# Kernel optimization log

Measured on AMD Instinct MI355X. Metric: run time of the kernel, lower is better.

Reference implementation:

```python
import math
import jax, jax.numpy as jnp
from jax import lax
import numpy as np

D_MODEL = 2048
BATCH = 16
SEQ = 256
DEPTH = 4
DEC_BATCH = 2
DEC_SEQ = 4096
PAST_LEN = 256

GRID_W = 64
NA_HEADS = 8
NA_DIM = 128
NA_WIN_R = 8
NA_WIN_C = 16
SG_GROUPS = 4
SG_DIM = 128
SG_CHUNK = 128
DF_HEADS = 4
DF_QK = 64
DF_V = 128
ROPE_THETA = 10000.0
NA_WIDTH = NA_HEADS * NA_DIM
SG_WIDTH = SG_GROUPS * SG_DIM
DF_WIDTH = DF_HEADS * DF_V
MIX_WIDTH = NA_WIDTH + SG_WIDTH + DF_WIDTH
IN_WIDTH = 3 * NA_WIDTH + 2 * SG_WIDTH + 4 * DF_HEADS * DF_QK + DF_WIDTH
PK_HEADS = 8
PK_QDIM = 256
PK_NKEYS = 128
PK_TOPK = 16
PK_EXPERTS = PK_NKEYS * PK_NKEYS
PK_TOKEN_BLOCK = 128
ATTN_BLOCK = 128
DN_ALPHA = (2 * DEPTH) ** 0.25
DN_BETA = (8 * DEPTH) ** -0.25
LN_EPS = 1e-5
RMS_EPS = 1e-6


def _layernorm(x, g, b):
    xf = x.astype(jnp.float32)
    mu = jnp.mean(xf, -1, keepdims=True)
    var = jnp.mean(jnp.square(xf - mu), -1, keepdims=True)
    return ((xf - mu) * lax.rsqrt(var + LN_EPS) * g.astype(jnp.float32) + b.astype(jnp.float32)).astype(x.dtype)


def _rmsnorm(x, g):
    xf = x.astype(jnp.float32)
    return (xf * lax.rsqrt(jnp.mean(xf * xf, -1, keepdims=True) + RMS_EPS) * g.astype(jnp.float32)).astype(x.dtype)


def _heads(a, n):
    B, T, _ = a.shape
    return a.reshape(B, T, n, -1).transpose(0, 2, 1, 3)


def _merge(o):
    B, H, T, d = o.shape
    return o.transpose(0, 2, 1, 3).reshape(B, T, H * d)


def _project(h, w_in_l):
    widths = [NA_WIDTH] * 3 + [SG_WIDTH] * 2 + [DF_HEADS * DF_QK] * 4 + [DF_WIDTH]
    cuts = np.cumsum(widths)[:-1].tolist()
    return jnp.split(h @ w_in_l, cuts, axis=-1)


def _axial_rope(n_tokens, dim, dtype):
    t = jnp.arange(n_tokens)
    row = (t // GRID_W).astype(jnp.float32)
    col = (t % GRID_W).astype(jnp.float32)
    n_freq = dim // 4
    inv = 1.0 / (ROPE_THETA ** (jnp.arange(n_freq, dtype=jnp.float32) / n_freq))
    ang = jnp.concatenate([row[:, None] * inv, col[:, None] * inv], -1)
    return jnp.cos(ang).astype(dtype), jnp.sin(ang).astype(dtype)


def _apply_rope(x, cos, sin):
    x1, x2 = jnp.split(x, 2, -1)
    return jnp.concatenate([x1 * cos - x2 * sin, x1 * sin + x2 * cos], -1)


def _sweep_queries(fn, qs):
    B, H, T, _ = qs[0].shape
    nb = T // ATTN_BLOCK
    blocks = tuple(q.reshape(B, H, nb, ATTN_BLOCK, q.shape[-1]).transpose(2, 0, 1, 3, 4) for q in qs)
    out = lax.map(lambda blk: fn(*blk), blocks)
    return out.transpose(1, 2, 0, 3, 4).reshape(B, H, T, out.shape[-1])


def _softmax_attn(q, k, v):
    scale = q.shape[-1] ** -0.5
    def blk(qb):
        s = jnp.einsum('bhqd,bhkd->bhqk', qb, k).astype(jnp.float32) * scale
        p = jax.nn.softmax(s, -1).astype(v.dtype)
        return jnp.einsum('bhqk,bhkd->bhqd', p, v)
    return _sweep_queries(blk, (q,))


def _diff_lambda(lp, lam_init):
    lf = lp.astype(jnp.float32)
    return jnp.exp(jnp.sum(lf[0] * lf[1])) - jnp.exp(jnp.sum(lf[2] * lf[3])) + lam_init


def _diff_attn(q1, q2, k1, k2, v, lam):
    scale = DF_QK ** -0.5
    def blk(a, b):
        p1 = jax.nn.softmax(jnp.einsum('bhqd,bhkd->bhqk', a, k1).astype(jnp.float32) * scale, -1)
        p2 = jax.nn.softmax(jnp.einsum('bhqd,bhkd->bhqk', b, k2).astype(jnp.float32) * scale, -1)
        return jnp.einsum('bhqk,bhkd->bhqd', (p1 - lam * p2).astype(v.dtype), v)
    return _sweep_queries(blk, (q1, q2))


def _neighbourhood_attn(q, k, v, k_ctx, v_ctx, rpb):
    B, H, T, d = q.shape
    rows = T // GRID_W
    wr = min(NA_WIN_R, rows)
    wc = NA_WIN_C
    scale = d ** -0.5
    qg = q.reshape(B, H, rows, GRID_W, d)
    kg = k.reshape(B, H, rows, GRID_W, d)
    vg = v.reshape(B, H, rows, GRID_W, d)
    cols = jnp.arange(GRID_W)
    col_start = jnp.clip(cols - wc // 2, 0, GRID_W - wc)
    col_idx = col_start[:, None] + jnp.arange(wc)[None, :]
    dc = col_idx - cols[:, None] + (NA_WIN_C - 1)

    def row_step(r):
        r0 = jnp.clip(r - wr // 2, 0, rows - wr)
        kb = lax.dynamic_slice_in_dim(kg, r0, wr, axis=2)
        vb = lax.dynamic_slice_in_dim(vg, r0, wr, axis=2)
        kw = jnp.take(kb, col_idx, axis=3)
        vw = jnp.take(vb, col_idx, axis=3)
        qr = lax.dynamic_index_in_dim(qg, r, axis=2, keepdims=False)
        dr = r0 + jnp.arange(wr) - r + (NA_WIN_R - 1)
        bias = rpb[:, dr[:, None, None], dc[None, :, :]].transpose(0, 2, 1, 3)
        s_loc = jnp.einsum('bhqd,bhrqjd->bhqrj', qr, kw).astype(jnp.float32) * scale + bias[None].astype(jnp.float32)
        s_ctx = jnp.einsum('bhqd,bhkd->bhqk', qr, k_ctx).astype(jnp.float32) * scale
        s = jnp.concatenate([s_loc.reshape(B, H, GRID_W, wr * wc), s_ctx], -1)
        p = jax.nn.softmax(s, -1).astype(v.dtype)
        p_loc = p[..., :wr * wc].reshape(B, H, GRID_W, wr, wc)
        p_ctx = p[..., wr * wc:]
        return jnp.einsum('bhqrj,bhrqjd->bhqd', p_loc, vw) + jnp.einsum('bhqk,bhkd->bhqd', p_ctx, v_ctx)

    out = lax.map(row_step, jnp.arange(rows))
    return out.transpose(1, 2, 0, 3, 4).reshape(B, H, T, d)


def _spatial_gate(u, v, ln_g, ln_b, w_s, b_s):
    B, T, _ = u.shape
    n = T // SG_CHUNK
    vn = _layernorm(v, ln_g, ln_b).reshape(B, n, SG_CHUNK, SG_GROUPS, SG_DIM)
    mixed = jnp.einsum('gpq,bnqgc->bnpgc', w_s, vn) + b_s.T[None, None, :, :, None]
    return u * mixed.reshape(B, T, SG_WIDTH)


def _mix_out(oa, ob, oc, subln_g, lam_init, w_out_l):
    oc = _rmsnorm(oc, subln_g) * (1.0 - lam_init)
    return jnp.concatenate([_merge(oa), ob, _merge(oc)], -1) @ w_out_l


def _mix_context(h, w_in_l, sg_ln_g_l, sg_ln_b_l, sg_w_l, sg_b_l, lam, subln_g, lam_init, w_out_l):
    qa, ka, va, u, v, q1, q2, k1, k2, vc = _project(h, w_in_l)
    qa, ka, va = (_heads(t, NA_HEADS) for t in (qa, ka, va))
    q1, q2, k1, k2, vc = (_heads(t, DF_HEADS) for t in (q1, q2, k1, k2, vc))
    oa = _softmax_attn(qa, ka, va)
    ob = _spatial_gate(u, v, sg_ln_g_l, sg_ln_b_l, sg_w_l, sg_b_l)
    oc = _diff_attn(q1, q2, k1, k2, vc, lam)
    return _mix_out(oa, ob, oc, subln_g, lam_init, w_out_l), (ka, va, k1, k2, vc)


def _mix_latent(h, caches, rpb, w_in_l, sg_ln_g_l, sg_ln_b_l, sg_w_l, sg_b_l, lam, subln_g, lam_init, w_out_l):
    ka_c, va_c, k1_c, k2_c, v_c = caches
    qa, ka, va, u, v, q1, q2, k1, k2, vc = _project(h, w_in_l)
    qa, ka, va = (_heads(t, NA_HEADS) for t in (qa, ka, va))
    cos, sin = _axial_rope(h.shape[1], DF_QK, h.dtype)
    q1, q2, k1, k2 = (_apply_rope(_heads(t, DF_HEADS), cos, sin) for t in (q1, q2, k1, k2))
    vc = _heads(vc, DF_HEADS)
    oa = _neighbourhood_attn(qa, ka, va, ka_c, va_c, rpb)
    ob = _spatial_gate(u, v, sg_ln_g_l, sg_ln_b_l, sg_w_l, sg_b_l)
    oc = _diff_attn(q1, q2, jnp.concatenate([k1, k1_c], 2), jnp.concatenate([k2, k2_c], 2),
                    jnp.concatenate([vc, v_c], 2), lam)
    return _mix_out(oa, ob, oc, subln_g, lam_init, w_out_l), ()


def _peer(x, w_q, sub_keys, u_tab, v_tab):
    B, T, D = x.shape
    n = B * T
    xt = x.reshape(n, D)
    q = (xt @ w_q).reshape(n, PK_HEADS, 2, PK_QDIM // 2)
    s = jnp.einsum('nhad,hakd->nhak', q, sub_keys).astype(jnp.float32)
    sv, si = lax.top_k(s, PK_TOPK)
    cand = sv[:, :, 0, :, None] + sv[:, :, 1, None, :]
    cand_idx = si[:, :, 0, :, None] * PK_NKEYS + si[:, :, 1, None, :]
    best, pos = lax.top_k(cand.reshape(n, PK_HEADS, PK_TOPK * PK_TOPK), PK_TOPK)
    idx = jnp.take_along_axis(cand_idx.reshape(n, PK_HEADS, PK_TOPK * PK_TOPK), pos, -1)
    g = jax.nn.softmax(best, -1).astype(x.dtype)
    nb = n // PK_TOKEN_BLOCK
    hk = PK_HEADS * PK_TOPK

    def blk(args):
        xb, ib, gb = args
        ue = jnp.take(u_tab, ib, axis=0)
        act = jax.nn.gelu(jnp.einsum('nkd,nd->nk', ue, xb), approximate=False)
        ve = jnp.take(v_tab, ib, axis=0)
        return jnp.einsum('nk,nkd->nd', gb * act, ve)

    out = lax.map(blk, (xt.reshape(nb, PK_TOKEN_BLOCK, D), idx.reshape(nb, PK_TOKEN_BLOCK, hk),
                        g.reshape(nb, PK_TOKEN_BLOCK, hk)))
    return out.reshape(B, T, D)


def _trunk_layer(x, cond, mix_fn, w_mod_l, b_mod_l, ln_g_l, ln_b_l, peer_w):
    mod = jax.nn.silu(cond) @ w_mod_l + b_mod_l
    sh1, sc1, g1, sh2, sc2, g2 = (m[..., None, :] for m in jnp.split(mod, 6, -1))
    y, ctx_tensors = mix_fn(x * (1 + sc1) + sh1)
    x = _layernorm(DN_ALPHA * x + g1 * y, ln_g_l[0], ln_b_l[0])
    y = _peer(x * (1 + sc2) + sh2, *peer_w)
    x = _layernorm(DN_ALPHA * x + g2 * y, ln_g_l[1], ln_b_l[1])
    return x, ctx_tensors


def setup_inputs(seed: int = 0) -> dict:
    key = jax.random.key(seed)
    ks = jax.random.split(key, 32)
    def nrm(k, shape, s=1.0):
        return jax.random.normal(k, shape, jnp.float32) * s
    L = PAST_LEN
    return {
        'x_prompt': nrm(ks[0], (BATCH, SEQ, D_MODEL)),
        'x_sample': nrm(ks[1], (DEC_BATCH, DEC_SEQ, D_MODEL)),
        'cache_na_k': nrm(ks[2], (DEC_BATCH, DEPTH, NA_HEADS, L, NA_DIM)),
        'cache_na_v': nrm(ks[3], (DEC_BATCH, DEPTH, NA_HEADS, L, NA_DIM)),
        'cache_df_k1': nrm(ks[4], (DEC_BATCH, DEPTH, DF_HEADS, L, DF_QK)),
        'cache_df_k2': nrm(ks[5], (DEC_BATCH, DEPTH, DF_HEADS, L, DF_QK)),
        'cache_df_v': nrm(ks[6], (DEC_BATCH, DEPTH, DF_HEADS, L, DF_V)),
        'c': nrm(ks[7], (DEC_BATCH, D_MODEL)),
        'c_ctx': nrm(ks[8], (D_MODEL,)),
        'w_mod': nrm(ks[9], (DEPTH, D_MODEL, 6 * D_MODEL), 0.5 * D_MODEL ** -0.5),
        'b_mod': nrm(ks[10], (DEPTH, 6 * D_MODEL), 0.02),
        'w_in': nrm(ks[11], (DEPTH, D_MODEL, IN_WIDTH), D_MODEL ** -0.5),
        'na_rpb': nrm(ks[12], (DEPTH, NA_HEADS, 2 * NA_WIN_R - 1, 2 * NA_WIN_C - 1), 0.05),
        'sg_ln_g': 1.0 + nrm(ks[13], (DEPTH, SG_WIDTH), 0.02),
        'sg_ln_b': nrm(ks[14], (DEPTH, SG_WIDTH), 0.02),
        'sg_w': nrm(ks[15], (DEPTH, SG_GROUPS, SG_CHUNK, SG_CHUNK), SG_CHUNK ** -0.5),
# ... rest of the reference not shown
```

## Files before the change

### kernel.hip

```cpp
#include <hip/hip_runtime.h>
#include <stdint.h>
#include <stdio.h>

#ifndef MEGA
#define MEGA 1
#endif
#ifndef PROBE_DUP
#define PROBE_DUP 0
#endif

typedef unsigned short bf16_t;
typedef short bf16x8 __attribute__((ext_vector_type(8)));
typedef float f32x4 __attribute__((ext_vector_type(4)));
typedef float f32x2 __attribute__((ext_vector_type(2)));
typedef unsigned u32x4 __attribute__((ext_vector_type(4)));
typedef unsigned u32x2 __attribute__((ext_vector_type(2)));
typedef __bf16 bf2_t __attribute__((ext_vector_type(2)));
typedef short s16x4 __attribute__((ext_vector_type(4)));
#define LAS __attribute__((address_space(3)))

constexpr int D = 2048;
constexpr int NP = 4096;
constexpr int NS = 8192;
constexpr int NT = NP + NS;
// ... 653 lines not shown
#pragma unroll
                            for (int n = 0; n < 2; ++n) *(f32x4*)(rp + (wc * 32 + n * 16 + 4 * fq) * 4) = acc[ai][hb][m][n];
                        }
                    }
                __syncthreads();
                const int r0 = (tid >> 6) * 32 + ((tid & 63) >> 5), c4 = tid & 31;
                float* dst = hd == 64 ? ob + (((size_t)b * DEPTH + l) * 4 + 2 * hb + (c4 >> 4)) * 256 * 64 + (c4 & 15) * 4
                                      : ob + (((size_t)b * DEPTH + l) * nh + hbase + hb) * 256 * 128 + c4 * 4;
#pragma unroll 1
                for (int h2 = 0; h2 < 2; ++h2) {
                    f32x4 v[8];
#pragma unroll
                    for (int i = 0; i < 8; ++i) v[i] = *(const f32x4*)(img + (r0 + 16 * h2 + 2 * i) * EPI_RS + c4 * 16);
#pragma unroll
                    for (int i = 0; i < 8; ++i) __builtin_nontemporal_store(v[i], (f32x4*)(dst + (size_t)(r0 + 16 * h2 + 2 * i) * hd));
                }
                __syncthreads();
            }
        }
    }
};
struct EpiF32 {
    float* C; int ldc;
    __device__ __forceinline__ void operator()(const f32x4 (&acc)[2][2][4][2], int brow, int bcol, int wr, int wc, int fr, int fq, char*, int) const {
#pragma unroll
        for (int ai = 0; ai < 2; ++ai)
#pragma unroll
            for (int m = 0; m < 4; ++m) {
                float* rp = C + (size_t)(brow + ai * HALF + wr * 64 + m * 16 + fr) * ldc + bcol + wc * 32 + 4 * fq;
#pragma unroll
                for (int bj = 0; bj < 2; ++bj)
#pragma unroll
                    for (int n = 0; n < 2; ++n) *(f32x4*)(rp + bj * HALF + n * 16) = acc[ai][bj][m][n];
            }
    }
};
struct EpiBf16 {
    bf16_t* C; int ldc;
    __device__ __forceinline__ void operator()(const f32x4 (&acc)[2][2][4][2], int brow, int bcol, int wr, int wc, int fr, int fq, char* img, int tid) const {
#pragma unroll
        for (int ai = 0; ai < 2; ++ai)
#pragma unroll
            for (int m = 0; m < 4; ++m) {
                char* rp = img + (ai * HALF + wr * 64 + m * 16 + fr) * EPI_RS + (wc * 32 + 4 * fq) * 2;
#pragma unroll
                for (int bj = 0; bj < 2; ++bj)
#pragma unroll
                    for (int n = 0; n < 2; ++n) {
                        const f32x4 v = acc[ai][bj][m][n];
                        u32x2 o; o[0] = pack_bf2(v[0], v[1]); o[1] = pack_bf2(v[2], v[3]);
                        *(u32x2*)(rp + (bj * HALF + n * 16) * 2) = o;
                    }
            }
        epi_flush_bf16(img, C + (size_t)brow * ldc + bcol, ldc, tid);
    }
};

template <class Epi>
__device__ __forceinline__ void gemm_phase(const bf16_t* A, const bf16_t* Bt, int M, int N, char* smem, const Epi& epi, int tid) {
    const int nM = M / BM, nN = N / BM;
    const __amdgpu_buffer_rsrc_t rA = __builtin_amdgcn_make_buffer_rsrc((void*)A, 0, M * D * 2, 0x00020000);
    const __amdgpu_buffer_rsrc_t rB = __builtin_amdgcn_make_buffer_rsrc((void*)Bt, 0, N * D * 2, 0x00020000);
    for (int i = 0;; ++i) {
        int pm, pn;
        if (!tile_of(i, nM, nN, pm, pn)) break;
        gemm_tile(rA, rB, pm * BM, pn * BM, (bf16_t*)smem, epi, tid);
        __syncthreads();
    }
}

struct AttnArgs {
    const bf16_t* q[2]; int ldq;
    const bf16_t* k[2][2]; const bf16_t* v[2];
    int ldk[2], ldv[2], nt[2];
    bf16_t* o;
    float scale_l2;
    const float* rpb; int r, r0;
    float lam, oml; const float* subg;
};
constexpr int VSTR = 288;
constexpr int ATT_GROUP_LDS = 40960;

template <int NMAP, int DQK, bool NA, bool SHARE>
__device__ __forceinline__ void attn_group(const AttnArgs& a, char* lds, int gtid, int ltid) {
    constexpr int NTH = SHARE ? 512 : 256;
    constexpr int TK = 64;
    constexpr int NSUB = TK / 64;
    constexpr int KSTR = DQK * 2;
    constexpr int KCH = DQK / 8;
    constexpr int KPT = NMAP * TK * KCH / NTH;
    constexpr int VPT = TK * 16 / NTH;
    constexpr int NS_ = DQK / 32;
    constexpr bool DB = SHARE;
    constexpr int BUFSZ = NMAP * TK * KSTR + TK * VSTR;
    char* Kt = lds;
    char* Vt = lds + NMAP * TK * KSTR;
    float* rpbl = (float*)(lds + BUFSZ);
    const int lane = gtid & 63, wg = gtid >> 6, fr = lane & 15, fq = lane >> 4;

    if (NA) { for (int i = gtid; i < 465; i += 256) rpbl[i] = a.rpb[i] * LOG2E; }

    bf16x8 Qf[NMAP][NS_];
#pragma unroll
    for (int mp = 0; mp < NMAP; ++mp)
#pragma unroll
        for (int s = 0; s < NS_; ++s)
            Qf[mp][s] = *(const bf16x8*)(a.q[mp] + (size_t)(wg * 16 + fr) * a.ldq + 32 * s + 8 * fq);

    f32x4 O[NMAP][8];
    float mrun[NMAP], lrun[NMAP];
#pragma unroll
    for (int mp = 0; mp < NMAP; ++mp) {
        mrun[mp] = -1e30f; lrun[mp] = 0.f;
#pragma unroll
        for (int c = 0; c < 8; ++c) O[mp][c] = (f32x4){0.f, 0.f, 0.f, 0.f};
    }

    const int T = (a.nt[0] + a.nt[1]) / NSUB;
    const int T0 = a.nt[0] / NSUB;
    int na_lo = 0, na_hi = 63;
    if (NA) { int lo = 16 * wg - 8; lo = lo < 0 ? 0 : (lo > 48 ? 48 : lo); int hi = 16 * wg + 7; hi = (hi < 0 ? 0 : (hi > 48 ? 48 : hi)) + 15; na_lo = lo; na_hi = hi; }
    u32x4 kreg[KPT], vreg[VPT];
    auto issue = [&](int t) {
        const bool s1 = t >= T0;
        const int tt = s1 ? t - T0 : t;
        const bf16_t* k0p = s1 ? a.k[1][0] : a.k[0][0];
        const bf16_t* k1p = s1 ? a.k[1][1] : a.k[0][1];
        const bf16_t* vp = s1 ? a.v[1] : a.v[0];
        const int ldk = s1 ? a.ldk[1] : a.ldk[0], ldv = s1 ? a.ldv[1] : a.ldv[0];
#pragma unroll
        for (int i = 0; i < KPT; ++i) {
            const int idx = ltid + NTH * i, mp = idx / (TK * KCH), rem = idx % (TK * KCH), row = rem / KCH, ch = rem % KCH;
            kreg[i] = *(const u32x4*)((NMAP == 2 && mp ? k1p : k0p) + (size_t)(tt * TK + row) * ldk + ch * 8);
        }
#pragma unroll
        for (int i = 0; i < VPT; ++i) {
            const int idx = ltid + NTH * i, row = idx >> 4, ch = idx & 15;
            vreg[i] = *(const u32x4*)(vp + (size_t)(tt * TK + row) * ldv + ch * 8);
        }
    };
    auto stash = [&](int buf) {
        char* Kb = lds + buf * BUFSZ; char* Vb = Kb + NMAP * TK * KSTR;
#pragma unroll
        for (int i = 0; i < KPT; ++i) {
            const int idx = ltid + NTH * i, mp = idx / (TK * KCH), rem = idx % (TK * KCH), row = rem / KCH, ch = rem % KCH;
            *(u32x4*)(Kb + (mp * TK + row) * KSTR + ((ch ^ (DQK == 64 ? ((row >> 1) & 7) : (row & 15))) * 16)) = kreg[i];
        }
#pragma unroll
        for (int i = 0; i < VPT; ++i) {
            const int idx = ltid + NTH * i, row = idx >> 4, ch = idx & 15;
            *(u32x4*)(Vb + row * VSTR + ch * 16) = vreg[i];
        }
    };
    const bool defer = DB && (ltid >> 8) != 0;
    const char* VB_ = Vt; const char* Vprev = Vt;
    bf16x8 Pf[NMAP][2];
            const int qq = (lane & 15) >> 2, pp = lane & 3;
            bf16x8 vfp[2][2][2];
#define VREAD(buf, cb) _Pragma("unroll") for (int c2 = 0; c2 < 2; ++c2) _Pragma("unroll") for (int ks = 0; ks < 2; ++ks) { \
                const char* base = VB_ + (32 * ks + 4 * fq + qq) * VSTR + (16 * ((cb) * 2 + c2) + 4 * pp) * 2; \
                const s16x4 v0 = __builtin_amdgcn_ds_read_tr16_b64_v4i16((LAS s16x4*)base); \
                const s16x4 v1 = __builtin_amdgcn_ds_read_tr16_b64_v4i16((LAS s16x4*)(base + 16 * VSTR)); \
                vfp[buf][c2][ks] = __builtin_shufflevector(v0, v1, 0, 1, 2, 3, 4, 5, 6, 7); }
#if PROBE_DUP == 40
#define VMMA(buf, cb) _Pragma("unroll") for (int c2 = 0; c2 < 2; ++c2) _Pragma("unroll") for (int ks = 0; ks < 2; ++ks) _Pragma("unroll") for (int mp = 0; mp < NMAP; ++mp) { \
                O[mp][(cb) * 2 + c2] = __builtin_amdgcn_mfma_f32_16x16x32_bf16(vfp[buf][c2][ks], Pf[mp][ks], O[mp][(cb) * 2 + c2], 0, 0, 0); \
                O[mp][(cb) * 2 + c2] = __builtin_amdgcn_mfma_f32_16x16x32_bf16(vfp[buf][c2][ks], Pf[mp][ks], O[mp][(cb) * 2 + c2], 0, 0, 0); }
#else
#define VMMA(buf, cb) _Pragma("unroll") for (int c2 = 0; c2 < 2; ++c2) _Pragma("unroll") for (int ks = 0; ks < 2; ++ks) _Pragma("unroll") for (int mp = 0; mp < NMAP; ++mp) \
                O[mp][(cb) * 2 + c2] = __builtin_amdgcn_mfma_f32_16x16x32_bf16(vfp[buf][c2][ks], Pf[mp][ks], O[mp][(cb) * 2 + c2], 0, 0, 0);
#endif
#define PV_REST __builtin_amdgcn_sched_barrier(0); VREAD(1, 1) __builtin_amdgcn_sched_barrier(0); VMMA(0, 0) __builtin_amdgcn_sched_barrier(0); VREAD(0, 2) \
                __builtin_amdgcn_sched_barrier(0); VMMA(1, 1) __builtin_amdgcn_sched_barrier(0); VREAD(1, 3) __builtin_amdgcn_sched_barrier(0); VMMA(0, 2) VMMA(1, 3)
    issue(0);
    if (DB) { stash(0); __syncthreads(); if (1 < T) issue(1); }
    int bcur = 0;
    for (int t = 0; t < T; ++t) {
        if (!DB) {
            __syncthreads();
            stash(0);
            __syncthreads();
            if (t + 1 < T) issue(t + 1);
        } else {
            Kt = lds + bcur * BUFSZ; Vt = Kt + NMAP * TK * KSTR;
        }

        const bool masked = NA && t < T0;
#pragma unroll
        for (int sub = 0; sub < NSUB; ++sub) {
            const char* Ks = Kt + sub * 64 * KSTR;
            const char* Vs = Vt + sub * 64 * VSTR;
            if (defer && t > 0) { VB_ = Vprev; VREAD(0, 0) PV_REST __builtin_amdgcn_sched_barrier(0); }
            f32x4 S[NMAP][4];
#pragma unroll
            for (int mp = 0; mp < NMAP; ++mp) {
                bf16x8 kfr[4][NS_];
#pragma unroll
                for (int kt = 0; kt < 4; ++kt)
#pragma unroll
                    for (int s = 0; s < NS_; ++s)
                        kfr[kt][s] = *(const bf16x8*)(Ks + (mp * TK + 16 * kt + fr) * KSTR + (((4 * s + fq) ^ (DQK == 64 ? (fr >> 1) : fr)) * 16));
                __builtin_amdgcn_sched_barrier(0);
#pragma unroll
                for (int kt = 0; kt < 4; ++kt) {
                    f32x4 sacc = (f32x4){0.f, 0.f, 0.f, 0.f};
                    const bool live = !masked || (16 * kt + 15 >= na_lo && 16 * kt <= na_hi);
                    if (live) {
#pragma unroll
                        for (int s = 0; s < NS_; ++s) sacc = __builtin_amdgcn_mfma_f32_16x16x32_bf16(kfr[kt][s], Qf[mp][s], sacc, 0, 0, 0);
                    }
                    S[mp][kt] = sacc;
                }
            }
            if (!defer) { VB_ = Vs; VREAD(0, 0) }
            __builtin_amdgcn_sched_barrier(0);
#pragma unroll
            for (int mp = 0; mp < NMAP; ++mp) {
                float tmax = -1e30f;
                if (NA && masked) {
#pragma unroll
                    for (int kt = 0; kt < 4; ++kt)
#pragma unroll
                        for (int j = 0; j < 4; ++j) {
                            const int cc = 16 * kt + 4 * fq + j, c = wg * 16 + fr;
                            int cs = c - 8; cs = cs < 0 ? 0 : (cs > 48 ? 48 : cs);
                            const bool ok = (cc >= cs) && (cc < cs + 16);
                            const int dr = a.r0 + t - a.r + 7, dc = cc - c + 15;
                            const float sv = ok ? S[mp][kt][j] * a.scale_l2 + rpbl[dr * 31 + (ok ? dc : 0)] : -__builtin_inff();
                            S[mp][kt][j] = sv;
                            tmax = fmaxf(tmax, sv);
                        }
                } else {
                    float rmax = -1e30f;
#pragma unroll
                    for (int kt = 0; kt < 4; ++kt) rmax = fmaxf(rmax, fmaxf(fmaxf(S[mp][kt][0], S[mp][kt][1]), fmaxf(S[mp][kt][2], S[mp][kt][3])));
                    tmax = rmax * a.scale_l2;
                }
                tmax = fmaxf(tmax, __shfl_xor(tmax, 16));
                tmax = fmaxf(tmax, __shfl_xor(tmax, 32));
                const bool rebase = !__all(tmax - mrun[mp] <= 8.0f);
                const float mnew = rebase ? fmaxf(mrun[mp], tmax) : mrun[mp];
                const float alpha = rebase ? __builtin_amdgcn_exp2f(mrun[mp] - mnew) : 1.0f;
                mrun[mp] = mnew;
                float ls = 0.f;
                if (NA && masked) {
#pragma unroll
                    for (int kt = 0; kt < 4; ++kt)
#pragma unroll
                        for (int j = 0; j < 4; ++j) { const float pe = __builtin_amdgcn_exp2f(S[mp][kt][j] - mnew); S[mp][kt][j] = pe; ls += pe; }
                } else {
#pragma unroll
                    for (int kt = 0; kt < 4; ++kt)
#pragma unroll
#if PROBE_DUP == 41
                        for (int j = 0; j < 4; ++j) { float xin = __builtin_fmaf(S[mp][kt][j], a.scale_l2, -mnew); const float pe = __builtin_amdgcn_exp2f(xin); asm volatile("" : "+v"(xin));
                            const float pe2 = __builtin_amdgcn_exp2f(xin); const float pe3 = __builtin_amdgcn_exp2f(xin * 0.5f); S[mp][kt][j] = pe; ls += pe + 0.0f * (pe2 + pe3); }
#else
                        for (int j = 0; j < 4; ++j) { const float pe = __builtin_amdgcn_exp2f(__builtin_fmaf(S[mp][kt][j], a.scale_l2, -mnew)); S[mp][kt][j] = pe; ls += pe; }
#endif
                }
                lrun[mp] = lrun[mp] * alpha + ls;
                if (rebase) {
#pragma unroll
                    for (int c = 0; c < 8; ++c) O[mp][c] *= alpha;
                }
#pragma unroll
                for (int ks = 0; ks < 2; ++ks) {
                    u32x4 w;
#if PROBE_DUP == 40
#define PH_ 0.5f *
#else
#define PH_
#endif
                    w[0] = pack_bf2(PH_ S[mp][2 * ks][0], PH_ S[mp][2 * ks][1]); w[1] = pack_bf2(PH_ S[mp][2 * ks][2], PH_ S[mp][2 * ks][3]);
                    w[2] = pack_bf2(PH_ S[mp][2 * ks + 1][0], PH_ S[mp][2 * ks + 1][1]); w[3] = pack_bf2(PH_ S[mp][2 * ks + 1][2], PH_ S[mp][2 * ks + 1][3]);
#undef PH_
                    Pf[mp][ks] = *(bf16x8*)&w;
                }
            }
            if (!defer) { PV_REST }
            Vprev = Vs;
        }
        if (DB) {
            const int bnext = bcur == 2 ? 0 : bcur + 1;
            if (t + 1 < T) stash(bnext);
            __syncthreads();
            if (t + 2 < T) issue(t + 2);
            bcur = bnext;
        }
    }
    if (defer) { VB_ = Vprev; VREAD(0, 0) PV_REST }
#undef PV_REST
#undef VREAD
#undef VMMA
    float inv[NMAP];
#pragma unroll
    for (int mp = 0; mp < NMAP; ++mp) {
        float l = lrun[mp]; l += __shfl_xor(l, 16); l += __shfl_xor(l, 32); inv[mp] = 1.0f / l;
    }
    bf16_t* orow = a.o + (size_t)(wg * 16 + fr) * D;
    if (NMAP == 1) {
#pragma unroll
        for (int c = 0; c < 8; ++c) {
            const f32x4 v = O[0][c] * inv[0];
            u32x2 o; o[0] = pack_bf2(v[0], v[1]); o[1] = pack_bf2(v[2], v[3]);
            *(u32x2*)(orow + 16 * c + 4 * fq) = o;
        }
    } else {
        f32x4 d[8]; float ss = 0.f;
#pragma unroll
        for (int c = 0; c < 8; ++c) {
            d[c] = O[0][c] * inv[0] - a.lam * (O[NMAP - 1][c] * inv[NMAP - 1]);
            ss += d[c][0] * d[c][0] + d[c][1] * d[c][1] + d[c][2] * d[c][2] + d[c][3] * d[c][3];
        }
        ss += __shfl_xor(ss, 16); ss += __shfl_xor(ss, 32);
        const float rn = rsqrtf(ss * (1.0f / 128.0f) + 1e-6f) * a.oml;
#pragma unroll
        for (int c = 0; c < 8; ++c) {
            const f32x4 g = *(const f32x4*)(a.subg + 16 * c + 4 * fq);
            const f32x4 v = d[c] * rn * g;
            u32x2 o; o[0] = pack_bf2(v[0], v[1]); o[1] = pack_bf2(v[2], v[3]);
            *(u32x2*)(orow + 16 * c + 4 * fq) = o;
        }
    }
    __syncthreads();
}

__device__ __forceinline__ void sg_unit(const Params& p, int l, int chunk, int g, char* smem, int tid) {
    constexpr int TSTR = 272;
    char* vnT = smem;
    float* stat = (float*)(smem + 128 * TSTR);
    const int t = tid, lane = t & 63, wid = t >> 6, fr = lane & 15, fq = lane >> 4;
    const int row0 = chunk * 128;
    {
        const int tok = t >> 2, part = t & 3;
        const bf16_t* vp = p.P() + (size_t)(row0 + tok) * INW + C_V + part * 128;
        float s = 0.f, q = 0.f;
#pragma unroll
        for (int i = 0; i < 16; ++i) {
            const u32x4 w = *(const u32x4*)(vp + i * 8);
#pragma unroll
            for (int j = 0; j < 4; ++j) { const float a = bf_lo(w[j]), b = bf_hi(w[j]); s += a + b; q += a * a + b * b; }
        }
        s += __shfl_xor(s, 1); s += __shfl_xor(s, 2); q += __shfl_xor(q, 1); q += __shfl_xor(q, 2);
        const float mean = s * (1.0f / 512.0f);
        const float var = fmaxf(q * (1.0f / 512.0f) - mean * mean, 0.f);
        if (part == 0) { stat[tok * 2] = mean; stat[tok * 2 + 1] = rsqrtf(var + 1e-5f); }
    }
    __syncthreads();
    {
        const int q = t & 127, part = t >> 7;
        const float mean = stat[q * 2], rstd = stat[q * 2 + 1];
        const bf16_t* vp = p.P() + (size_t)(row0 + q) * INW + C_V + g * 128 + part * 32;
        const float* lg = p.vec() + V_SGLNG + (size_t)l * 512 + g * 128 + part * 32;
        const float* lb = p.vec() + V_SGLNB + (size_t)l * 512 + g * 128 + part * 32;
#pragma unroll
        for (int i = 0; i < 4; ++i) {
            const u32x4 w = *(const u32x4*)(vp + i * 8);
#pragma unroll
            for (int j = 0; j < 4; ++j) {
                const int c = part * 32 + i * 8 + 2 * j;
                const float a = (bf_lo(w[j]) - mean) * rstd * lg[i * 8 + 2 * j] + lb[i * 8 + 2 * j];
                const float b = (bf_hi(w[j]) - mean) * rstd * lg[i * 8 + 2 * j + 1] + lb[i * 8 + 2 * j + 1];
                const unsigned pk = pack_bf2(a, b);
                *(bf16_t*)(vnT + c * TSTR + q * 2) = (bf16_t)(pk & 0xffff);
                *(bf16_t*)(vnT + (c + 1) * TSTR + q * 2) = (bf16_t)(pk >> 16);
            }
        }
    }
    __syncthreads();
    {
        bf16x8 Af[4];
#pragma unroll
        for (int s = 0; s < 4; ++s) Af[s] = *(const bf16x8*)(vnT + (16 * wid + fr) * TSTR + (32 * s + 8 * fq) * 2);
        const bf16_t* ws = p.sgwB() + ((size_t)l * 4 + g) * 128 * 128;
#pragma unroll
        for (int pt = 0; pt < 8; ++pt) {
            f32x4 acc = (f32x4){0.f, 0.f, 0.f, 0.f};
#pragma unroll
            for (int s = 0; s < 4; ++s) {
                const bf16x8 bfr = *(const bf16x8*)(ws + (size_t)(16 * pt + fr) * 128 + 32 * s + 8 * fq);
                acc = __builtin_amdgcn_mfma_f32_16x16x32_bf16(Af[s], bfr, acc, 0, 0, 0);
            }
            const int pos = 16 * pt + fr, c = 16 * wid + 4 * fq;
            const float bias = p.vec()[V_SGB + ((size_t)l * 4 + g) * 128 + pos];
            const bf16_t* up = p.P() + (size_t)(row0 + pos) * INW + C_U + g * 128 + c;
            const u32x2 uw = *(const u32x2*)up;
            u32x2 o;
            o[0] = pack_bf2(bf_lo(uw[0]) * (acc[0] + bias), bf_hi(uw[0]) * (acc[1] + bias));
            o[1] = pack_bf2(bf_lo(uw[1]) * (acc[2] + bias), bf_hi(uw[1]) * (acc[3] + bias));
            *(u32x2*)(p.MIX() + (size_t)(row0 + pos) * D + 1024 + g * 128 + c) = o;
        }
    }
    __syncthreads();
}

__device__ __forceinline__ void phase_mixers(const Params& p0, int l, char* smem, int tid0) {
    constexpr int U_CL = 256, U_NA = 512, U_AC = 256, U_CC = 128, U_SG = 384;
#if PROBE_DUP >= 10
    constexpr int PLO = PROBE_DUP == 10 ? 0 : (PROBE_DUP == 11 ? U_CL : (PROBE_DUP == 12 ? U_CL + U_NA : U_CL + U_NA + U_AC + U_CC));
    constexpr int PHI = PROBE_DUP == 10 ? U_CL : (PROBE_DUP == 11 ? U_CL + U_NA : (PROBE_DUP == 12 ? U_CL + U_NA + U_AC + U_CC : U_CL + U_NA + U_AC + U_CC + U_SG));
#pragma unroll 1
    for (int rep = 0; rep < 2; ++rep)
    for (int u = (rep ? PLO : 0) + blockIdx.x; u < (rep ? PHI : U_CL + U_NA + U_AC + U_CC + U_SG); u += gridDim.x) {
#else
    for (int u = blockIdx.x; u < U_CL + U_NA + U_AC + U_CC + U_SG; u += gridDim.x) {
#endif
        Params p = p0; int tid = tid0; asm volatile("" : "+s"(p.ws), "+v"(tid));
        const int t = tid, grp = t >> 8, gtid = t & 255;
        char* glds = smem + grp * ATT_GROUP_LDS;
        const float lam = p.lam()[l], oml = 1.0f - lam_init_of(l);
        if (u >= U_CL + U_NA + U_AC + U_CC) { const int v = u - (U_CL + U_NA + U_AC + U_CC); sg_unit(p, l, v >> 2, v & 3, smem, tid); continue; }
        AttnArgs a;
        a.rpb = nullptr; a.r = 0; a.r0 = 0; a.lam = lam; a.oml = oml; a.subg = p.vec() + V_SUBG + (size_t)l * 128;
        a.q[1] = nullptr; a.k[0][1] = nullptr; a.k[1][0] = nullptr; a.k[1][1] = nullptr; a.v[1] = nullptr;
        a.ldk[1] = 0; a.ldv[1] = 0; a.nt[1] = 0; a.ldq = INW; a.ldk[0] = INW; a.ldv[0] = INW;
        if (u < U_CL || u >= U_CL + U_NA + U_AC) {
            const bool lat = u < U_CL;
            int b, h, qc; size_t rb;
            if (lat) { b = u >> 7; h = (u >> 5) & 3; qc = (u & 31) * 2 + grp; rb = (size_t)NP + (size_t)b * 4096; }
            else { const int v = u - (U_CL + U_NA + U_AC); b = v >> 3; h = (v >> 1) & 3; qc = (v & 1) * 2 + grp; rb = (size_t)b * 256; }
            const bf16_t* Pb = p.P() + rb * INW;
            a.q[0] = Pb + (size_t)(qc * 64) * INW + C_Q1 + h * 64; a.q[1] = Pb + (size_t)(qc * 64) * INW + C_Q2 + h * 64;
            a.k[0][0] = Pb + C_K1 + h * 64; a.k[0][1] = Pb + C_K2 + h * 64; a.v[0] = Pb + C_VC + h * 128; a.nt[0] = lat ? 64 : 4;
            if (lat) {
                const size_t cb = ((size_t)(b * DEPTH + l) * 4 + h) * 256;
                a.k[1][0] = p.cdk1() + cb * 64; a.k[1][1] = p.cdk2() + cb * 64; a.v[1] = p.cdv() + cb * 128; a.ldk[1] = 64; a.ldv[1] = 128; a.nt[1] = 4;
            }
            a.o = p.MIX() + (rb + (size_t)qc * 64) * D + 1536 + h * 128;
            a.scale_l2 = 0.125f * LOG2E;
            attn_group<2, 64, false, true>(a, smem, gtid, t);
        } else if (u < U_CL + U_NA) {
            const int v = u - U_CL, b = v >> 8, hp = (v >> 6) & 3, r = v & 63, h = hp * 2 + grp;
            int r0 = r - 4; r0 = r0 < 0 ? 0 : (r0 > 56 ? 56 : r0);
            const size_t rb = (size_t)NP + (size_t)b * 4096;
            const bf16_t* Pb = p.P() + rb * INW;
            a.q[0] = Pb + (size_t)(r * 64) * INW + C_QA + h * 128;
            a.k[0][0] = Pb + (size_t)(r0 * 64) * INW + C_KA + h * 128; a.v[0] = Pb + (size_t)(r0 * 64) * INW + C_VA + h * 128; a.nt[0] = 8;
            const size_t cb = ((size_t)(b * DEPTH + l) * 8 + h) * 256 * 128;
            a.k[1][0] = p.cnak() + cb; a.v[1] = p.cnav() + cb; a.ldk[1] = 128; a.ldv[1] = 128; a.nt[1] = 4;
            a.o = p.MIX() + (rb + (size_t)r * 64) * D + h * 128;
            a.scale_l2 = 0.08838834764831845f * LOG2E;
            a.rpb = p.vec() + V_RPB + ((size_t)l * 8 + h) * 465; a.r = r; a.r0 = r0;
            attn_group<1, 128, true, false>(a, glds, gtid, gtid);
        } else {
            const int v = u - U_CL - U_NA, b = v >> 4, h = (v >> 1) & 7, qc = (v & 1) * 2 + grp;
            const bf16_t* Pb = p.P() + (size_t)(b * 256) * INW;
            a.q[0] = Pb + (size_t)(qc * 64) * INW + C_QA + h * 128;
            a.k[0][0] = Pb + C_KA + h * 128; a.v[0] = Pb + C_VA + h * 128; a.nt[0] = 4;
            a.o = p.MIX() + (size_t)(b * 256 + qc * 64) * D + h * 128;
            a.scale_l2 = 0.08838834764831845f * LOG2E;
            attn_group<1, 128, false, true>(a, smem, gtid, t);
        }
    }
}

template <int CTRL> __device__ __forceinline__ int dpp_i(int v) { return __builtin_amdgcn_update_dpp(0, v, CTRL, 0xf, 0xf, true); }
__device__ __forceinline__ int imax(int a, int b) { return a > b ? a : b; }
__device__ __forceinline__ int f2ord(float f) { const int b = __float_as_int(f); return b ^ ((b >> 31) & 0x7fffffff); }
__device__ __forceinline__ float ord2f(int o) { return __int_as_float(o ^ ((o >> 31) & 0x7fffffff)); }

constexpr int PL_SCR1 = 16384, PL_LIST = 32768, PL_LIST_BYTES = 16384;

__device__ __forceinline__ void select_scores_topk(const Params& p, int l, int row0, int h, int ha, int hh_slot, float* tkv, int* tki, int fr, int fq) {
    bf16x8 Qf[4];
#pragma unroll
    for (int s = 0; s < 4; ++s) Qf[s] = *(const bf16x8*)(p.Qp() + (size_t)(row0 + fr) * D + h * 256 + ha * 128 + 32 * s + 8 * fq);
    const bf16_t* kb = p.keysB() + (((size_t)l * 8 + h) * 2 + ha) * 128 * 128;
    int pk[4][8];
#pragma unroll
    for (int nt = 0; nt < 8; ++nt) {
        f32x4 acc = (f32x4){0.f, 0.f, 0.f, 0.f};
#pragma unroll
        for (int s = 0; s < 4; ++s) {
            const bf16x8 kf = *(const bf16x8*)(kb + (size_t)(16 * nt + fr) * 128 + 32 * s + 8 * fq);
            acc = __builtin_amdgcn_mfma_f32_16x16x32_bf16(Qf[s], kf, acc, 0, 0, 0);
        }
#pragma unroll
        for (int j = 0; j < 4; ++j) pk[j][nt] = (f2ord(acc[j]) & ~127) | (127 - (16 * nt + fr));
    }
#pragma unroll 1
    for (int rd = 0; rd < 16; ++rd) {
#pragma unroll
        for (int j = 0; j < 4; ++j) {
            int m = imax(imax(imax(pk[j][0], pk[j][1]), imax(pk[j][2], pk[j][3])), imax(imax(pk[j][4], pk[j][5]), imax(pk[j][6], pk[j][7])));
            m = imax(m, dpp_i<0xB1>(m)); m = imax(m, dpp_i<0x4E>(m)); m = imax(m, dpp_i<0x141>(m)); m = imax(m, dpp_i<0x140>(m));
#pragma unroll
            for (int nt = 0; nt < 8; ++nt) pk[j][nt] = pk[j][nt] == m ? (int)0x80000000 : pk[j][nt];
            if (fr == 0) {
                const int tok = 4 * fq + j;
                tkv[((tok * 4 + hh_slot) * 2 + ha) * 16 + rd] = ord2f(m & ~127);
                tki[((tok * 4 + hh_slot) * 2 + ha) * 16 + rd] = 127 - (m & 127);
            }
        }
    }
}
__device__ __forceinline__ void staircase_cells(int sub, int (&cell)[7]) {
#pragma unroll
    for (int m = 0; m < 7; ++m) {
        const int n = sub + 8 * m;
        int i = 0, base = 0; bool go = true;
#pragma unroll
        for (int ii = 0; ii < 16; ++ii) { const int cnt = 16 / (ii + 1); go = go && (n >= base + cnt); if (go) { base += cnt; i = ii + 1; } }
        cell[m] = n < 50 ? i * 16 + (n - base) : -1;
    }
}
__device__ __forceinline__ void select_stage2(int tok, int h2, int sub, const int (&cell)[7], const float* tkv, const int* tki, int* idl, float* gl, int hq) {
    const float* v0 = tkv + ((tok * 4 + h2) * 2 + 0) * 16; const float* v1 = tkv + ((tok * 4 + h2) * 2 + 1) * 16;
    const int* i0 = tki + ((tok * 4 + h2) * 2 + 0) * 16;   const int* i1 = tki + ((tok * 4 + h2) * 2 + 1) * 16;
    int cp[7];
#pragma unroll
    for (int m = 0; m < 7; ++m) {
        const bool ok = cell[m] >= 0;
        const int c = ok ? cell[m] : 0;
        const float cv = v0[c >> 4] + v1[c & 15];
        cp[m] = ok ? ((f2ord(cv) & ~255) | (255 - c)) : (int)0x80000000;
    }
    int bidx[16];
#pragma unroll
    for (int rd = 0; rd < 16; ++rd) {
        int m = imax(imax(imax(cp[0], cp[1]), imax(cp[2], cp[3])), imax(imax(cp[4], cp[5]), cp[6]));
        m = imax(m, dpp_i<0xB1>(m)); m = imax(m, dpp_i<0x4E>(m)); m = imax(m, dpp_i<0x141>(m));
#pragma unroll
        for (int q = 0; q < 7; ++q) cp[q] = cp[q] == m ? (int)0x80000000 : cp[q];
        bidx[rd] = 255 - (m & 255);
    }
    if (sub == 0) {
        float best[16], e[16], sum = 0.f;
#pragma unroll
        for (int rd = 0; rd < 16; ++rd) best[rd] = v0[bidx[rd] >> 4] + v1[bidx[rd] & 15];
#pragma unroll
        for (int rd = 0; rd < 16; ++rd) { e[rd] = __expf(best[rd] - best[0]); sum += e[rd]; }
        const float inv = 1.0f / sum;
        const int ob = tok * 128 + (hq * 4 + h2) * 16;
#pragma unroll
        for (int rd = 0; rd < 16; ++rd) {
            const int c = bidx[rd];
            idl[ob + rd] = i0[c >> 4] * 128 + i1[c & 15];
            gl[ob + rd] = e[rd] * inv;
        }
    }
}
template <int NH>
__device__ __forceinline__ void select_wave(const Params& p, int l, char* scr, int lane, int tb, int hq, int hs0, char* list) {
    const int fr = lane & 15, fq = lane >> 4;
    float* tkv = (float*)scr; int* tki = (int*)(scr + 8192);
#pragma unroll 1
    for (int hw = 0; hw < 2 * NH; ++hw) select_scores_topk(p, l, tb * 16, hq * 4 + hs0 + (hw >> 1), hw & 1, hs0 + (hw >> 1), tkv, tki, fr, fq);
    asm volatile("s_waitcnt lgkmcnt(0)" ::: "memory");
    int cell[7]; staircase_cells(lane & 7, cell);
#pragma unroll 1
    for (int ps = 0; ps < 2 * NH; ++ps) {
        const int pr = ps * 8 + (lane >> 3);
        select_stage2(NH == 1 ? pr : pr >> 1, hs0 + (NH == 1 ? 0 : (pr & 1)), lane & 7, cell, tkv, tki, (int*)list, (float*)(list + 8192), hq);
    }
}

typedef int v8i_t __attribute__((ext_vector_type(8)));
constexpr int PW_SCR = 65536, PW_STRIDE = 5632;
__device__ __forceinline__ void apply_token(const Params& p, int l, int lane, int r, const int* idl, const int id0, const int id1, const float g0, const float g1, char* wscr) {
    const unsigned char* Ul = p.Ub() + (size_t)l * NEXP * ROW4;
    const unsigned char* Vl = p.Vb() + (size_t)l * NEXP * ROW4;
    {
        const int fr = lane & 15, fq = lane >> 4;
        {
            float rr[32];
#pragma unroll
            for (int v = 0; v < 4; ++v) {
                const u32x4 q = *(const u32x4*)(p.H() + (size_t)r * D + lane * 32 + 8 * v);
#pragma unroll
                for (int j = 0; j < 4; ++j) { rr[8 * v + 2 * j] = 0.25f * bf_lo(q[j]); rr[8 * v + 2 * j + 1] = 0.25f * bf_hi(q[j]); }
            }
#pragma unroll
            for (int lv = 0; lv < 4; ++lv) {
                u32x4 o;
#pragma unroll
                for (int w = 0; w < 4; ++w) {
                    unsigned pk = 0;
                    pk = __builtin_amdgcn_cvt_scalef32_pk_fp4_f32(pk, rr[8 * w], rr[8 * w + 1], 1.0f, 0);
                    pk = __builtin_amdgcn_cvt_scalef32_pk_fp4_f32(pk, rr[8 * w + 2], rr[8 * w + 3], 1.0f, 1);
                    pk = __builtin_amdgcn_cvt_scalef32_pk_fp4_f32(pk, rr[8 * w + 4], rr[8 * w + 5], 1.0f, 2);
                    pk = __builtin_amdgcn_cvt_scalef32_pk_fp4_f32(pk, rr[8 * w + 6], rr[8 * w + 7], 1.0f, 3);
                    o[w] = pk;
                    if (lv < 3) {
                        const f32x2 d0 = __builtin_amdgcn_cvt_scalef32_pk_f32_fp4(pk, 1.0f, 0), d1 = __builtin_amdgcn_cvt_scalef32_pk_f32_fp4(pk, 1.0f, 1);
                        const f32x2 d2 = __builtin_amdgcn_cvt_scalef32_pk_f32_fp4(pk, 1.0f, 2), d3 = __builtin_amdgcn_cvt_scalef32_pk_f32_fp4(pk, 1.0f, 3);
// ... 324 lines not shown
```

Measured before the change: 5.593 ms.

## Drop deferred PV pipelining, return to double buffering, and swizzle attention unit order

Removes the deferred P·V scheme, where the second thread group ran the previous sub-tile's V matmul while computing the current scores. Each sub-tile now does scores, softmax and P·V in order. K/V staging goes from a three-buffer LDS ring back to two buffers indexed by t&1. The work-unit index for the latent differential-attention and neighbourhood-attention units is also permuted, so consecutive blocks take units from different heads, batches and rows, which may spread load or improve cache locality. This trades compute/LDS overlap for lower register pressure and simpler scheduling.

```diff
diff --git a/kernel.hip b/kernel.hip
--- a/kernel.hip
+++ b/kernel.hip
@@ -829,13 +829,48 @@
             *(u32x4*)(Vb + row * VSTR + ch * 16) = vreg[i];
         }
     };
-    const bool defer = DB && (ltid >> 8) != 0;
-    const char* VB_ = Vt; const char* Vprev = Vt;
-    bf16x8 Pf[NMAP][2];
+    issue(0);
+    if (DB) { stash(0); __syncthreads(); if (1 < T) issue(1); }
+    for (int t = 0; t < T; ++t) {
+        if (!DB) {
+            __syncthreads();
+            stash(0);
+            __syncthreads();
+            if (t + 1 < T) issue(t + 1);
+        } else {
+            Kt = lds + (t & 1) * BUFSZ; Vt = Kt + NMAP * TK * KSTR;
+        }
+
+        const bool masked = NA && t < T0;
+#pragma unroll
+        for (int sub = 0; sub < NSUB; ++sub) {
+            const char* Ks = Kt + sub * 64 * KSTR;
+            const char* Vs = Vt + sub * 64 * VSTR;
+            f32x4 S[NMAP][4];
+#pragma unroll
+            for (int mp = 0; mp < NMAP; ++mp) {
+                bf16x8 kfr[4][NS_];
+#pragma unroll
+                for (int kt = 0; kt < 4; ++kt)
+#pragma unroll
+                    for (int s = 0; s < NS_; ++s)
+                        kfr[kt][s] = *(const bf16x8*)(Ks + (mp * TK + 16 * kt + fr) * KSTR + (((4 * s + fq) ^ (DQK == 64 ? (fr >> 1) : fr)) * 16));
+                __builtin_amdgcn_sched_barrier(0);
+#pragma unroll
+                for (int kt = 0; kt < 4; ++kt) {
+                    f32x4 sacc = (f32x4){0.f, 0.f, 0.f, 0.f};
+                    const bool live = !masked || (16 * kt + 15 >= na_lo && 16 * kt <= na_hi);
+                    if (live) {
+#pragma unroll
+                        for (int s = 0; s < NS_; ++s) sacc = __builtin_amdgcn_mfma_f32_16x16x32_bf16(kfr[kt][s], Qf[mp][s], sacc, 0, 0, 0);
+                    }
+                    S[mp][kt] = sacc;
+                }
+            }
             const int qq = (lane & 15) >> 2, pp = lane & 3;
             bf16x8 vfp[2][2][2];
 #define VREAD(buf, cb) _Pragma("unroll") for (int c2 = 0; c2 < 2; ++c2) _Pragma("unroll") for (int ks = 0; ks < 2; ++ks) { \
-                const char* base = VB_ + (32 * ks + 4 * fq + qq) * VSTR + (16 * ((cb) * 2 + c2) + 4 * pp) * 2; \
+                const char* base = Vs + (32 * ks + 4 * fq + qq) * VSTR + (16 * ((cb) * 2 + c2) + 4 * pp) * 2; \
                 const s16x4 v0 = __builtin_amdgcn_ds_read_tr16_b64_v4i16((LAS s16x4*)base); \
                 const s16x4 v1 = __builtin_amdgcn_ds_read_tr16_b64_v4i16((LAS s16x4*)(base + 16 * VSTR)); \
                 vfp[buf][c2][ks] = __builtin_shufflevector(v0, v1, 0, 1, 2, 3, 4, 5, 6, 7); }
@@ -847,50 +882,9 @@
 #define VMMA(buf, cb) _Pragma("unroll") for (int c2 = 0; c2 < 2; ++c2) _Pragma("unroll") for (int ks = 0; ks < 2; ++ks) _Pragma("unroll") for (int mp = 0; mp < NMAP; ++mp) \
                 O[mp][(cb) * 2 + c2] = __builtin_amdgcn_mfma_f32_16x16x32_bf16(vfp[buf][c2][ks], Pf[mp][ks], O[mp][(cb) * 2 + c2], 0, 0, 0);
 #endif
-#define PV_REST __builtin_amdgcn_sched_barrier(0); VREAD(1, 1) __builtin_amdgcn_sched_barrier(0); VMMA(0, 0) __builtin_amdgcn_sched_barrier(0); VREAD(0, 2) \
-                __builtin_amdgcn_sched_barrier(0); VMMA(1, 1) __builtin_amdgcn_sched_barrier(0); VREAD(1, 3) __builtin_amdgcn_sched_barrier(0); VMMA(0, 2) VMMA(1, 3)
-    issue(0);
-    if (DB) { stash(0); __syncthreads(); if (1 < T) issue(1); }
-    int bcur = 0;
-    for (int t = 0; t < T; ++t) {
-        if (!DB) {
-            __syncthreads();
-            stash(0);
-            __syncthreads();
-            if (t + 1 < T) issue(t + 1);
-        } else {
-            Kt = lds + bcur * BUFSZ; Vt = Kt + NMAP * TK * KSTR;
-        }
-
-        const bool masked = NA && t < T0;
-#pragma unroll
-        for (int sub = 0; sub < NSUB; ++sub) {
-            const char* Ks = Kt + sub * 64 * KSTR;
-            const char* Vs = Vt + sub * 64 * VSTR;
-            if (defer && t > 0) { VB_ = Vprev; VREAD(0, 0) PV_REST __builtin_amdgcn_sched_barrier(0); }
-            f32x4 S[NMAP][4];
-#pragma unroll
-            for (int mp = 0; mp < NMAP; ++mp) {
-                bf16x8 kfr[4][NS_];
-#pragma unroll
-                for (int kt = 0; kt < 4; ++kt)
-#pragma unroll
-                    for (int s = 0; s < NS_; ++s)
-                        kfr[kt][s] = *(const bf16x8*)(Ks + (mp * TK + 16 * kt + fr) * KSTR + (((4 * s + fq) ^ (DQK == 64 ? (fr >> 1) : fr)) * 16));
-                __builtin_amdgcn_sched_barrier(0);
-#pragma unroll
-                for (int kt = 0; kt < 4; ++kt) {
-                    f32x4 sacc = (f32x4){0.f, 0.f, 0.f, 0.f};
-                    const bool live = !masked || (16 * kt + 15 >= na_lo && 16 * kt <= na_hi);
-                    if (live) {
-#pragma unroll
-                        for (int s = 0; s < NS_; ++s) sacc = __builtin_amdgcn_mfma_f32_16x16x32_bf16(kfr[kt][s], Qf[mp][s], sacc, 0, 0, 0);
-                    }
-                    S[mp][kt] = sacc;
-                }
-            }
-            if (!defer) { VB_ = Vs; VREAD(0, 0) }
+            VREAD(0, 0)
             __builtin_amdgcn_sched_barrier(0);
+            bf16x8 Pf[NMAP][2];
 #pragma unroll
             for (int mp = 0; mp < NMAP; ++mp) {
                 float tmax = -1e30f;
@@ -955,21 +949,28 @@
                     Pf[mp][ks] = *(bf16x8*)&w;
                 }
             }
-            if (!defer) { PV_REST }
-            Vprev = Vs;
+            __builtin_amdgcn_sched_barrier(0);
+            VREAD(1, 1)
+            __builtin_amdgcn_sched_barrier(0);
+            VMMA(0, 0)
+            __builtin_amdgcn_sched_barrier(0);
+            VREAD(0, 2)
+            __builtin_amdgcn_sched_barrier(0);
+            VMMA(1, 1)
+            __builtin_amdgcn_sched_barrier(0);
+            VREAD(1, 3)
+            __builtin_amdgcn_sched_barrier(0);
+            VMMA(0, 2)
+            VMMA(1, 3)
+#undef VREAD
+#undef VMMA
         }
         if (DB) {
-            const int bnext = bcur == 2 ? 0 : bcur + 1;
-            if (t + 1 < T) stash(bnext);
+            if (t + 1 < T) stash((t + 1) & 1);
             __syncthreads();
             if (t + 2 < T) issue(t + 2);
-            bcur = bnext;
-        }
-    }
-    if (defer) { VB_ = Vprev; VREAD(0, 0) PV_REST }
-#undef PV_REST
-#undef VREAD
-#undef VMMA
+        }
+    }
     float inv[NMAP];
 #pragma unroll
     for (int mp = 0; mp < NMAP; ++mp) {
@@ -1095,7 +1096,8 @@
         if (u < U_CL || u >= U_CL + U_NA + U_AC) {
             const bool lat = u < U_CL;
             int b, h, qc; size_t rb;
-            if (lat) { b = u >> 7; h = (u >> 5) & 3; qc = (u & 31) * 2 + grp; rb = (size_t)NP + (size_t)b * 4096; }
+            const int ux = ((u & 7) << 5) | (u >> 3);
+            if (lat) { b = ux >> 7; h = (ux >> 5) & 3; qc = (ux & 31) * 2 + grp; rb = (size_t)NP + (size_t)b * 4096; }
             else { const int v = u - (U_CL + U_NA + U_AC); b = v >> 3; h = (v >> 1) & 3; qc = (v & 1) * 2 + grp; rb = (size_t)b * 256; }
             const bf16_t* Pb = p.P() + rb * INW;
             a.q[0] = Pb + (size_t)(qc * 64) * INW + C_Q1 + h * 64; a.q[1] = Pb + (size_t)(qc * 64) * INW + C_Q2 + h * 64;
@@ -1108,7 +1110,8 @@
             a.scale_l2 = 0.125f * LOG2E;
             attn_group<2, 64, false, true>(a, smem, gtid, t);
         } else if (u < U_CL + U_NA) {
-            const int v = u - U_CL, b = v >> 8, hp = (v >> 6) & 3, r = v & 63, h = hp * 2 + grp;
+            const int v0 = u - U_CL, v = ((v0 & 7) << 6) | ((v0 >> 8) << 5) | ((v0 & 255) >> 3);
+            const int b = v >> 8, hp = (v >> 6) & 3, r = v & 63, h = hp * 2 + grp;
             int r0 = r - 4; r0 = r0 < 0 ? 0 : (r0 > 56 ? 56 : r0);
             const size_t rb = (size_t)NP + (size_t)b * 4096;
             const bf16_t* Pb = p.P() + rb * INW;
```

Result: no change. 5.548 ms (-0.8%).
